# Performance work log

Hardware: AMD Instinct MI355X
Metric: run time of the kernel (lower is better)

Reference implementation:

```python
"""Hybrid decoder layer with parallel head groups: RetNet multi-scale retention and HGRN2 gated linear recurrence.

The two token mixers share one normalised input, one combined input projection and one output projection.
The layer is sandwiched by a Conformer-style macaron pair of half-step SwiGLU FFNs, and a final RMSNorm
is applied at the end.
Input x: (BATCH, SEQ, D_MODEL) float32. Output: (BATCH, SEQ, D_MODEL).
"""
import jax, jax.numpy as jnp
from jax import lax
import numpy as np

D_MODEL = 2048
BATCH = 2
SEQ = 8192
DEPTH = 1

RET_HEADS = 4
RET_HEAD_DIM = D_MODEL // 8
RET_WIDTH = RET_HEADS * RET_HEAD_DIM
HGRN_HEADS = 8
HGRN_HEAD_DIM = D_MODEL // 16
HGRN_WIDTH = HGRN_HEADS * HGRN_HEAD_DIM
MIX_WIDTH = RET_WIDTH + HGRN_WIDTH
IN_COLS = 4 * RET_WIDTH + 4 * HGRN_WIDTH
D_FF = ((8 * D_MODEL // 3 + 255) // 256) * 256
RET_CHUNK = 128
HGRN_CHUNK = 64
ROPE_BASE = 10000.0
EPS = 1e-6
FFN_RESIDUAL_WEIGHT = 0.5


def rmsnorm(x, g):
    x32 = x.astype(jnp.float32)
    y = x32 * lax.rsqrt(jnp.mean(x32 * x32, axis=-1, keepdims=True) + EPS)
    return (y * g.astype(jnp.float32)).astype(x.dtype)


def swiglu(h, w_gate, w_up, w_down):
    return (jax.nn.silu(h @ w_gate) * (h @ w_up)) @ w_down


def rope(x):
    d = x.shape[-1]
    s = x.shape[1]
    inv = jnp.power(ROPE_BASE, -jnp.arange(0, d, 2, dtype=jnp.float32) / d)
    ang = jnp.arange(s, dtype=jnp.float32)[:, None] * inv[None, :]
    cos = jnp.cos(ang)[None, :, None, :]
    sin = jnp.sin(ang)[None, :, None, :]
    x32 = x.astype(jnp.float32)
    x1, x2 = x32[..., : d // 2], x32[..., d // 2:]
    return jnp.concatenate([x1 * cos - x2 * sin, x2 * cos + x1 * sin], axis=-1)


def retention_chunkwise(q, k, v):
    """Causal multi-scale retention, chunkwise-recurrent form. q,k: (B,S,H,dk), v: (B,S,H,dv)."""
    b, s, h, dk = q.shape
    dv = v.shape[-1]
    c = RET_CHUNK
    n = s // c
    log_gamma = jnp.log(1.0 - jnp.exp2(-5.0 - jnp.arange(h, dtype=jnp.float32)))
    q = q.astype(jnp.float32).reshape(b, n, c, h, dk)
    k = k.astype(jnp.float32).reshape(b, n, c, h, dk)
    v = v.astype(jnp.float32).reshape(b, n, c, h, dv)
    idx = jnp.arange(c, dtype=jnp.float32)
    rel = idx[:, None] - idx[None, :]
    mask = rel >= 0
    decay = jnp.where(mask[None], jnp.exp(log_gamma[:, None, None] * jnp.where(mask, rel, 0.0)[None]), 0.0)
    scores = jnp.einsum('bnihd,bnjhd->bnhij', q, k) * decay[None, None]
    inner = jnp.einsum('bnhij,bnjhe->bnihe', scores, v)
    k_dec = k * jnp.exp(log_gamma[None, :] * (c - 1.0 - idx)[:, None])[None, None, :, :, None]
    kv = jnp.einsum('bnjhd,bnjhe->nbhde', k_dec, v)
    g_chunk = jnp.exp(log_gamma * c)[None, :, None, None]

    def step(state, kv_n):
        return g_chunk * state + kv_n, state

    _, r_prev = lax.scan(step, jnp.zeros((b, h, dk, dv), jnp.float32), kv)
    q_dec = q * jnp.exp(log_gamma[None, :] * (idx + 1.0)[:, None])[None, None, :, :, None]
    cross = jnp.einsum('bnihd,nbhde->bnihe', q_dec, r_prev)
    return (inner + cross).reshape(b, s, h, dv)


def hgrn2_chunkwise(q, k, v, log_f):
    """S_t = diag(f_t) S_{t-1} + k_t v_t^T, o_t = S_t^T q_t, with k_t = 1 - f_t. Inputs (B,S,H,d)."""
    b, s, h, dk = q.shape
    dv = v.shape[-1]
    c = HGRN_CHUNK
    n = s // c

    def to_chunks(t):
        return t.astype(jnp.float32).reshape(b, n, c, h, t.shape[-1]).transpose(1, 0, 3, 2, 4)

    causal = jnp.tril(jnp.ones((c, c), dtype=bool))

    def step(state, inp):
        q_c, k_c, v_c, lf_c = inp
        cum = jnp.cumsum(lf_c, axis=-2)
        diff = cum[:, :, :, None, :] - cum[:, :, None, :, :]
        pair_decay = jnp.exp(jnp.where(causal[:, :, None], diff, -jnp.inf))
        attn = jnp.einsum('bhtd,bhjd,bhtjd->bhtj', q_c, k_c, pair_decay)
        o = jnp.einsum('bhtj,bhje->bhte', attn, v_c) + jnp.einsum('bhtd,bhde->bhte', q_c * jnp.exp(cum), state)
        last = cum[:, :, -1:, :]
        state = jnp.exp(last[:, :, 0, :])[..., None] * state + jnp.einsum('bhjd,bhje->bhde', k_c * jnp.exp(last - cum), v_c)
        return state, o

    _, o = lax.scan(step, jnp.zeros((b, h, dk, dv), jnp.float32),
                    (to_chunks(q), to_chunks(k), to_chunks(v), to_chunks(log_f)))
    return o.transpose(1, 0, 3, 2, 4).reshape(b, s, h, dv)


def hgrn_lower_bounds(lb_logits):
    """Per-layer forget-gate lower bounds, cumulative softmax over layers (+ one reserved slot so lb < 1)."""
    logits = jnp.concatenate([lb_logits.astype(jnp.float32), jnp.zeros((1, lb_logits.shape[-1]), jnp.float32)], axis=0)
    return jnp.cumsum(jax.nn.softmax(logits, axis=0), axis=0)[:DEPTH]


def hybrid_mixer(h, w_in, ret_norm_g, lb, hgrn_norm_g, w_out):
    b, s, _ = h.shape
    proj = h @ w_in
    splits = np.cumsum([RET_WIDTH] * 4 + [HGRN_WIDTH] * 3).tolist()
    rq, rk, rv, rg, hq, hf, hi, hg = jnp.split(proj, splits, axis=-1)
    rq = rope(rq.reshape(b, s, RET_HEADS, RET_HEAD_DIM)) * (RET_HEAD_DIM ** -0.5)
    rk = rope(rk.reshape(b, s, RET_HEADS, RET_HEAD_DIM))
    ret = retention_chunkwise(rq, rk, rv.reshape(b, s, RET_HEADS, RET_HEAD_DIM))
    mu = jnp.mean(ret, axis=-1, keepdims=True)
    var = jnp.mean(jnp.square(ret - mu), axis=-1, keepdims=True)
    ret = ((ret - mu) * lax.rsqrt(var + EPS)).reshape(b, s, RET_WIDTH)
    ret = ret * ret_norm_g.astype(jnp.float32) * jax.nn.silu(rg.astype(jnp.float32))
    z = hf.astype(jnp.float32).reshape(b, s, HGRN_HEADS, HGRN_HEAD_DIM)
    lbh = lb.reshape(HGRN_HEADS, HGRN_HEAD_DIM)
    f = lbh + (1.0 - lbh) * jax.nn.sigmoid(z)
    key = (1.0 - lbh) * jax.nn.sigmoid(-z)
    hq_act = jax.nn.silu(hq.astype(jnp.float32)).reshape(b, s, HGRN_HEADS, HGRN_HEAD_DIM)
    hv = hi.reshape(b, s, HGRN_HEADS, HGRN_HEAD_DIM)
    hg_out = hgrn2_chunkwise(hq_act, key, hv, jnp.log(f))
    hg_out = (hg_out * lax.rsqrt(jnp.mean(hg_out * hg_out, axis=-1, keepdims=True) + EPS)).reshape(b, s, HGRN_WIDTH)
    hg_out = hg_out * hgrn_norm_g.astype(jnp.float32) * jax.nn.silu(hg.astype(jnp.float32))
    merged = jnp.concatenate([ret, hg_out], axis=-1).astype(h.dtype)
    return merged @ w_out


def setup_inputs(seed: int = 0) -> dict:
    key = jax.random.key(seed)
    ks = jax.random.split(key, 16)
    f32 = jnp.float32

    def w(k, shape, fan_in):
        return jax.random.normal(k, shape, f32) * (fan_in ** -0.5)

    def gain(k, shape):
        return 1.0 + 0.02 * jax.random.normal(k, shape, f32)

    return {
        "x": jax.random.normal(ks[0], (BATCH, SEQ, D_MODEL), f32),
        "ffn1_norm": gain(ks[1], (DEPTH, D_MODEL)),
        "ffn1_w_gate": w(ks[2], (DEPTH, D_MODEL, D_FF), D_MODEL),
        "ffn1_w_up": w(ks[3], (DEPTH, D_MODEL, D_FF), D_MODEL),
        "ffn1_w_down": w(ks[4], (DEPTH, D_FF, D_MODEL), D_FF),
        "mix_norm": gain(ks[5], (DEPTH, D_MODEL)),
        "w_in": w(ks[6], (DEPTH, D_MODEL, IN_COLS), D_MODEL),
        "ret_norm_g": gain(ks[7], (DEPTH, RET_WIDTH)),
        "hgrn_lb_logits": 0.5 * jax.random.normal(ks[8], (DEPTH, HGRN_WIDTH), f32),
        "hgrn_norm_g": gain(ks[9], (DEPTH, HGRN_WIDTH)),
        "w_out": w(ks[10], (DEPTH, MIX_WIDTH, D_MODEL), MIX_WIDTH),
        "ffn2_norm": gain(ks[11], (DEPTH, D_MODEL)),
        "ffn2_w_gate": w(ks[12], (DEPTH, D_MODEL, D_FF), D_MODEL),
        "ffn2_w_up": w(ks[13], (DEPTH, D_MODEL, D_FF), D_MODEL),
        "ffn2_w_down": w(ks[14], (DEPTH, D_FF, D_MODEL), D_FF),
        "final_norm": gain(ks[15], (D_MODEL,)),
    }


def reference(x, ffn1_norm, ffn1_w_gate, ffn1_w_up, ffn1_w_down, mix_norm, w_in, ret_norm_g,
              hgrn_lb_logits, hgrn_norm_g, w_out, ffn2_norm, ffn2_w_gate, ffn2_w_up, ffn2_w_down, final_norm):
    lbs = hgrn_lower_bounds(hgrn_lb_logits)
    for l in range(DEPTH):
        y = swiglu(rmsnorm(x, ffn1_norm[l]), ffn1_w_gate[l], ffn1_w_up[l], ffn1_w_down[l])
        x = x + (FFN_RESIDUAL_WEIGHT * y).astype(x.dtype)
        y = hybrid_mixer(rmsnorm(x, mix_norm[l]), w_in[l], ret_norm_g[l], lbs[l], hgrn_norm_g[l], w_out[l])
        x = x + y.astype(x.dtype)
        y = swiglu(rmsnorm(x, ffn2_norm[l]), ffn2_w_gate[l], ffn2_w_up[l], ffn2_w_down[l])
        x = x + (FFN_RESIDUAL_WEIGHT * y).astype(x.dtype)
    return rmsnorm(x, final_norm)
```

## Files before the change

### kernel.hip

```cpp
#include <hip/hip_runtime.h>
#include <hip/hip_cooperative_groups.h>
#include <cstdio>
#include <cstdint>
namespace cg = cooperative_groups;

#define MK_LASTP 10
#define MK_SKIP 0
#define PG8_ALIGN 1
#ifndef MK_DUP
#define MK_DUP -1
#endif
#ifndef MK_PER_PHASE
#define MK_PER_PHASE 0
#endif

#define LAS __attribute__((address_space(3)))
#define DI __device__ __forceinline__
typedef unsigned short bf16_t;
typedef short bf16x8 __attribute__((ext_vector_type(8)));
typedef short s16x4 __attribute__((ext_vector_type(4)));
typedef float f32x4 __attribute__((ext_vector_type(4)));
typedef unsigned u32x4 __attribute__((ext_vector_type(4)));
typedef unsigned u32x2 __attribute__((ext_vector_type(2)));

constexpr int SEQ = 8192, M = 16384, D = 2048, FF = 5632, NIN = 8192;
constexpr int PP = NIN + 64;
constexpr float EPS = 1e-6f;
constexpr int COL_RQ = 0, COL_HQ = 1024, COL_RK = 2048, COL_RV = 3072, COL_RG = 4096, COL_HF = 5120, COL_HI = 6144, COL_HG = 7168;
constexpr size_t MiB = 1u << 20;
constexpr size_t WS_SS1 = 0, WS_SS2 = 64 * 1024, WS_SS3 = 128 * 1024;
constexpr size_t WS_BAR = 256 * 1024;
constexpr size_t WS_DEC = 1 * MiB;
constexpr size_t WS_WGU = 2 * MiB, WS_WD = 46 * MiB, WS_WIN = 68 * MiB, WS_WOUT = 100 * MiB;
constexpr size_t WS_XN = 108 * MiB;
constexpr size_t WS_RS = 108 * MiB;
constexpr size_t WS_PROJ = 172 * MiB;
constexpr size_t WS_H = 172 * MiB;
constexpr size_t WS_HS = 432 * MiB;
constexpr size_t WS_END = 496 * MiB;
constexpr int LDS_BYTES = 147456, LDS_MISC = 143360;
constexpr int NWAVES = 8, NTHR = 512;

typedef float f32x2_t __attribute__((ext_vector_type(2)));
typedef __bf16 bf16x2_t __attribute__((ext_vector_type(2)));
DI unsigned cvt_pk_bf16(float lo, float hi) { const f32x2_t v = {lo, hi}; return __builtin_bit_cast(unsigned, __builtin_convertvector(v, bf16x2_t)); }
DI float bf2f(unsigned short v) { return __uint_as_float(((unsigned)v) << 16); }
DI float bflo(unsigned w) { return __uint_as_float(w << 16); }
DI float bfhi(unsigned w) { return __uint_as_float(w & 0xffff0000u); }
DI float siluf(float x) { return x * __builtin_amdgcn_rcpf(1.f + __expf(-x)); }
DI size_t blk_off(int row, int col, int ntK) { return ((size_t)((row >> 8) * ntK + (col >> 6)) << 14) + (size_t)(((row & 255) << 6) + (col & 63)); }
DI float wave_sum(float v) {
#pragma unroll
    for (int o = 1; o < 64; o <<= 1) v += __shfl_xor(v, o);
    return v;
}

namespace pg8 {
constexpr int BM = 256, BK = 64, HALF = 128, HTB = HALF * BK * 2, STAGE_BYTES = 8 * HTB, NXCD = 8, WGM = 4;
__host__ __device__ __forceinline__ int lds_byte(int r, int c) { const int st = (r >> 4) * 2 + (c >> 5), rr = r & 15, cc = c & 31, ob = rr * 64 + cc * 2; return st * 1024 + (ob ^ (((ob >> 9) & 1) << 5)); }
__host__ __device__ __forceinline__ void stage_rc(int b, int& R, int& C) { const int st = b / 1024, sb = b % 1024, swz = sb ^ (((sb >> 9) & 1) << 5); R = (st >> 1) * 16 + swz / 64; C = (st & 1) * 32 + (swz % 64) / 2; }
__host__ __device__ __forceinline__ int perm32(int rho) { const int n = rho >> 4, i = rho & 15; return 8 * (i >> 2) + 4 * n + (i & 3); }
struct Unit { int pm, pn; };
struct Gemm { const bf16_t* A; const bf16_t* Bt; int M, N, K, lda; };
struct StaticOrder {
    int nM, nN, nwg, G, c;
    __device__ void init(int M_, int N_, int G_, int c_) { nM = M_ / BM; nN = N_ / BM; nwg = nM * nN; G = G_; c = c_; }
    __device__ bool next(int i, Unit& u) const {
        const long L = (long)i * G + c; if (L >= nwg) return false;
        int wgid = (int)L; { const int q = nwg / NXCD, r = nwg % NXCD, xcd = wgid % NXCD, off = wgid / NXCD; wgid = (xcd < r ? xcd * (q + 1) : r * (q + 1) + (xcd - r) * q) + off; }
        const int nig = WGM * nN, gid = wgid / nig, fm = gid * WGM, gsz = (nM - fm) < WGM ? (nM - fm) : WGM;
        u.pm = fm + ((wgid % nig) % gsz); u.pn = (wgid % nig) / gsz; return true;
    }
};

struct EpiGateUp {
    static constexpr bool PERM = true;
    bf16_t* H; const float* rowss; bool cheap;
    DI void operator()(const f32x4 (&acc)[2][2][4][2], const Unit& u, int wr, int wc, int fr, int fq) const {
        const int row0 = u.pm * BM + wr * 64 + fr, col0 = u.pn * HALF + wc * 32 + 8 * fq;
        float rsv[2][4];
#pragma unroll
        for (int ai = 0; ai < 2; ++ai)
#pragma unroll
            for (int m = 0; m < 4; ++m) rsv[ai][m] = rowss ? rowss[row0 + ai * HALF + m * 16] : 0.f;
        __builtin_amdgcn_sched_barrier(0);
#pragma unroll
        for (int ai = 0; ai < 2; ++ai)
#pragma unroll
            for (int m = 0; m < 4; ++m) {
                const int row = row0 + ai * HALF + m * 16;
                float rs = 1.f; if (rowss) rs = __builtin_amdgcn_rsqf(rsv[ai][m] * (1.f / D) + EPS);
                float h[8];
#pragma unroll
                for (int n = 0; n < 2; ++n)
#pragma unroll
                    for (int i = 0; i < 4; ++i) { const float g = acc[ai][0][m][n][i] * rs, up = acc[ai][1][m][n][i] * rs; h[4 * n + i] = cheap ? g + up : siluf(g) * up; }
                u32x4 w; w.x = cvt_pk_bf16(h[0], h[1]); w.y = cvt_pk_bf16(h[2], h[3]); w.z = cvt_pk_bf16(h[4], h[5]); w.w = cvt_pk_bf16(h[6], h[7]);
                *(u32x4*)(H + blk_off(row, col0, FF / 64)) = w;
            }
    }
};
struct EpiResid {
    static constexpr bool PERM = false;
    const float* base; float* out; float alpha; const float* gnext; bf16_t* XN; float* rowss;
    DI void operator()(const f32x4 (&acc)[2][2][4][2], const Unit& u, int wr, int wc, int fr, int fq) const {
        const int row0 = u.pm * BM + wr * 64 + fr, col0 = u.pn * BM + wc * 32 + 4 * fq;
        f32x4 gv[2][2];
#pragma unroll
        for (int bj = 0; bj < 2; ++bj)
#pragma unroll
            for (int n = 0; n < 2; ++n) gv[bj][n] = gnext ? *(const f32x4*)(gnext + col0 + bj * HALF + n * 16) : (f32x4){1.f, 1.f, 1.f, 1.f};
#pragma unroll
        for (int ai = 0; ai < 2; ++ai) {
            f32x4 bv[4][2][2];
#pragma unroll
            for (int m = 0; m < 4; ++m)
#pragma unroll
                for (int bj = 0; bj < 2; ++bj)
#pragma unroll
                    for (int n = 0; n < 2; ++n) bv[m][bj][n] = *(const f32x4*)(base + (size_t)(row0 + ai * HALF + m * 16) * D + col0 + bj * HALF + n * 16);
            __builtin_amdgcn_sched_barrier(0);
#pragma unroll
            for (int m = 0; m < 4; ++m) {
                const int row = row0 + ai * HALF + m * 16; const size_t off = (size_t)row * D + col0; float ss = 0.f;
#pragma unroll
                for (int bj = 0; bj < 2; ++bj)
#pragma unroll
                    for (int n = 0; n < 2; ++n) {
                        const f32x4 v = bv[m][bj][n] + acc[ai][bj][m][n] * alpha;
                        *(f32x4*)(out + off + bj * HALF + n * 16) = v;
                        ss += (v[0] * v[0] + v[1] * v[1]) + (v[2] * v[2] + v[3] * v[3]);
                        if (XN) { const f32x4 t = v * gv[bj][n]; u32x2 w; w.x = cvt_pk_bf16(t[0], t[1]); w.y = cvt_pk_bf16(t[2], t[3]); *(u32x2*)(XN + blk_off(row, col0 + bj * HALF + n * 16, D / 64)) = w; }
                    }
                ss += __shfl_xor(ss, 16); ss += __shfl_xor(ss, 32);
                if (rowss && fq == 0) atomicAdd(rowss + row, ss);
            }
            __builtin_amdgcn_sched_barrier(0);
        }
    }
};
struct EpiProj {
    static constexpr bool PERM = true;
    bf16_t* P; const float* rowss;
    DI void operator()(const f32x4 (&acc)[2][2][4][2], const Unit& u, int wr, int wc, int fr, int fq) const {
        const int row0 = u.pm * BM + wr * 64 + fr, col0 = u.pn * BM + wc * 32 + 8 * fq, type = u.pn >> 2;
        float rsv[2][4];
#pragma unroll
        for (int ai = 0; ai < 2; ++ai)
#pragma unroll
            for (int m = 0; m < 4; ++m) rsv[ai][m] = rowss[row0 + ai * HALF + m * 16];
        __builtin_amdgcn_sched_barrier(0);
        if (type == 0 || type == 2) {
            const float qs = (type == 0) ? 0.0625f : 1.f;
            float invf[8];
#pragma unroll
            for (int j = 0; j < 8; ++j) invf[j] = exp2f(-(float)(wc * 32 + 8 * fq + j) * (13.287712379549449f / 128.f));
#pragma unroll
            for (int ai = 0; ai < 2; ++ai)
#pragma unroll
                for (int m = 0; m < 4; ++m) {
                    const int row = row0 + ai * HALF + m * 16; const float rs = __builtin_amdgcn_rsqf(rsv[ai][m] * (1.f / D) + EPS) * qs;
                    const float pos = (float)(row & (SEQ - 1));
                    float o1[8], o2[8];
#pragma unroll
                    for (int n = 0; n < 2; ++n)
// ... 4 lines not shown
                            const float x1 = acc[ai][0][m][n][i] * rs, x2 = acc[ai][1][m][n][i] * rs;
                            o1[4 * n + i] = x1 * cs - x2 * sn; o2[4 * n + i] = x2 * cs + x1 * sn;
                        }
                    u32x4 w; w.x = cvt_pk_bf16(o1[0], o1[1]); w.y = cvt_pk_bf16(o1[2], o1[3]); w.z = cvt_pk_bf16(o1[4], o1[5]); w.w = cvt_pk_bf16(o1[6], o1[7]);
                    *(u32x4*)(P + (size_t)row * PP + col0) = w;
                    w.x = cvt_pk_bf16(o2[0], o2[1]); w.y = cvt_pk_bf16(o2[2], o2[3]); w.z = cvt_pk_bf16(o2[4], o2[5]); w.w = cvt_pk_bf16(o2[6], o2[7]);
                    *(u32x4*)(P + (size_t)row * PP + col0 + HALF) = w;
                }
        } else {
            const bool act = (type == 1 || type == 4 || type == 7);
#pragma unroll
            for (int ai = 0; ai < 2; ++ai)
#pragma unroll
                for (int m = 0; m < 4; ++m) {
                    const int row = row0 + ai * HALF + m * 16; const float rs = __builtin_amdgcn_rsqf(rsv[ai][m] * (1.f / D) + EPS);
#pragma unroll
                    for (int bj = 0; bj < 2; ++bj) {
                        float v[8];
#pragma unroll
                        for (int n = 0; n < 2; ++n)
#pragma unroll
                            for (int i = 0; i < 4; ++i) { const float x = acc[ai][bj][m][n][i] * rs; v[4 * n + i] = act ? siluf(x) : x; }
                        u32x4 w; w.x = cvt_pk_bf16(v[0], v[1]); w.y = cvt_pk_bf16(v[2], v[3]); w.z = cvt_pk_bf16(v[4], v[5]); w.w = cvt_pk_bf16(v[6], v[7]);
                        *(u32x4*)(P + (size_t)row * PP + col0 + bj * HALF) = w;
                    }
                }
        }
    }
};

template <class Epi>
DI void gemm_phase(LAS unsigned char* lds, const Gemm g, const StaticOrder& S, const Epi& E) {
    const int tid = threadIdx.x, wid = __builtin_amdgcn_readfirstlane(tid >> 6), lane = tid & 63, wr = wid >> 2, wc = wid & 3, fr = lane & 15, fq = lane >> 4;
    const int K = g.K, nt = K / BK, lda = g.lda; const bool ablk = (lda == 0);
    unsigned voffA[2], voffB[2];
#pragma unroll
    for (int i = 0; i < 2; ++i) { int R, C; stage_rc(tid * 16 + i * 8192, R, C); const int Rb = Epi::PERM ? ((R & ~31) + perm32(R & 31)) : R;
        voffA[i] = ablk ? (unsigned)(R * 64 + C) * 2u : (unsigned)(R * lda + C) * 2u; voffB[i] = (unsigned)(Rb * 64 + C) * 2u; }
    const size_t kstepB = 32768, kstepA = ablk ? (size_t)32768 : (size_t)(BK * 2);
    const size_t hstepB = 16384, hstepA = ablk ? (size_t)16384 : (size_t)HALF * lda * 2;
    const size_t tstepB = (size_t)nt * 32768, tstepA = ablk ? (size_t)nt * 32768 : 2 * hstepA;
    const unsigned ldsw = (unsigned)wid * 1024u;
    const int aoff = lds_byte(wr * 64 + fr, fq * 8), boff = lds_byte(wc * 32 + fr, fq * 8);
#define PG8_SA(b, h) (((b) * 2 + (h)) * HTB)
#define PG8_SB(b, h) ((4 + (b) * 2 + (h)) * HTB)
#define PG8_STAGE(bufoff, gbase, voff) do { _Pragma("unroll") for (int _i = 0; _i < 2; ++_i) \
        __builtin_amdgcn_global_load_lds((const unsigned*)((const char*)(gbase) + (voff)[_i]), (LAS unsigned*)(lds + (bufoff) + ldsw + _i * 8192), 16, 0, 0); } while (0)
#define PG8_LDA(dst, b, h) do { _Pragma("unroll") for (int m = 0; m < 4; ++m) _Pragma("unroll") for (int k = 0; k < 2; ++k) dst[m][k] = *(const LAS bf16x8*)(lds + PG8_SA(b, h) + aoff + m * 2048 + k * 1024); } while (0)
#define PG8_LDB(dst, b, h) do { _Pragma("unroll") for (int n = 0; n < 2; ++n) _Pragma("unroll") for (int k = 0; k < 2; ++k) dst[n][k] = *(const LAS bf16x8*)(lds + PG8_SB(b, h) + boff + n * 2048 + k * 1024); } while (0)
#define PG8_MMA(ai, bj, At, Bt) do { __builtin_amdgcn_s_setprio(1); _Pragma("unroll") for (int m = 0; m < 4; ++m) _Pragma("unroll") for (int n = 0; n < 2; ++n) _Pragma("unroll") for (int k = 0; k < 2; ++k) \
        acc[ai][bj][m][n] = __builtin_amdgcn_mfma_f32_16x16x32_bf16(Bt[n][k], At[m][k], acc[ai][bj][m][n], 0, 0, 0); __builtin_amdgcn_s_setprio(0); } while (0)
#define PG8_WAIT_V(n) asm volatile("s_waitcnt vmcnt(" #n ")" ::: "memory")
#define PG8_WAIT_L(n) asm volatile("s_waitcnt lgkmcnt(" #n ")" ::: "memory")
#define PG8_BAR __builtin_amdgcn_s_barrier()
#define PG8_SCHED __builtin_amdgcn_sched_barrier(0)
    Unit cur, nxt; int ui = 0;
    if (!S.next(0, cur)) return;
    f32x4 acc[2][2][4][2];
#pragma unroll
    for (int a = 0; a < 2; ++a)
#pragma unroll
        for (int b = 0; b < 2; ++b)
#pragma unroll
            for (int m = 0; m < 4; ++m)
#pragma unroll
                for (int n = 0; n < 2; ++n) acc[a][b][m][n] = (f32x4){0.f, 0.f, 0.f, 0.f};
    bf16x8 At[4][2], B0[2][2], B1[2][2];
    const char* cA = (const char*)g.A + (size_t)cur.pm * tstepA; const char* cB = (const char*)g.Bt + (size_t)cur.pn * tstepB;
    PG8_STAGE(PG8_SB(0, 0), cB, voffB); PG8_STAGE(PG8_SB(0, 1), cB + hstepB, voffB); PG8_STAGE(PG8_SA(0, 0), cA, voffA); PG8_STAGE(PG8_SA(0, 1), cA + hstepA, voffA);
    if (wr == 1) PG8_BAR;
    PG8_WAIT_V(2); PG8_BAR;
    PG8_STAGE(PG8_SB(1, 0), cB + kstepB, voffB); PG8_STAGE(PG8_SA(1, 0), cA + kstepA, voffA); PG8_STAGE(PG8_SB(1, 1), cB + hstepB + kstepB, voffB);
    PG8_WAIT_V(6); PG8_BAR;
    for (;;) {
        const bool has_next = S.next(ui + 1, nxt);
        const char* nA = has_next ? (const char*)g.A + (size_t)nxt.pm * tstepA : cA; const char* nB = has_next ? (const char*)g.Bt + (size_t)nxt.pn * tstepB : cB;
        for (int t = 0; t < nt; t += 2) {
            const bool last = (t == nt - 2);
            const char* a1 = cA + (size_t)(t + 1) * kstepA;
            const char* a2 = last ? nA : cA + (size_t)(t + 2) * kstepA; const char* b2 = last ? nB : cB + (size_t)(t + 2) * kstepB;
            const char* a3 = a2 + kstepA; const char* b3 = b2 + kstepB;
            PG8_LDB(B0, 0, 0); PG8_LDB(B1, 0, 1); PG8_SCHED; PG8_LDA(At, 0, 0); PG8_STAGE(PG8_SA(1, 1), a1 + hstepA, voffA);
            PG8_WAIT_V(8); PG8_WAIT_L(0); PG8_BAR; PG8_MMA(0, 0, At, B0); PG8_MMA(0, 1, At, B1); PG8_BAR; PG8_SCHED;
            PG8_LDA(At, 0, 1); PG8_STAGE(PG8_SB(0, 0), b2, voffB); PG8_STAGE(PG8_SB(0, 1), b2 + hstepB, voffB); PG8_STAGE(PG8_SA(0, 0), a2, voffA);
            PG8_WAIT_V(8); PG8_WAIT_L(0); PG8_BAR; PG8_MMA(1, 0, At, B0); PG8_MMA(1, 1, At, B1); PG8_BAR; PG8_SCHED;
            PG8_LDB(B0, 1, 0); PG8_LDB(B1, 1, 1); PG8_SCHED; PG8_LDA(At, 1, 0); PG8_STAGE(PG8_SA(0, 1), a2 + hstepA, voffA);
            PG8_WAIT_V(8); PG8_WAIT_L(0); PG8_BAR; PG8_MMA(0, 0, At, B0); PG8_MMA(0, 1, At, B1); PG8_BAR; PG8_SCHED;
            PG8_LDA(At, 1, 1); PG8_STAGE(PG8_SB(1, 0), b3, voffB); PG8_STAGE(PG8_SB(1, 1), b3 + hstepB, voffB); PG8_STAGE(PG8_SA(1, 0), a3, voffA);
            PG8_WAIT_V(8); PG8_WAIT_L(0); PG8_BAR; PG8_MMA(1, 0, At, B0); PG8_MMA(1, 1, At, B1); PG8_BAR; PG8_SCHED;
        }
#if PG8_ALIGN
        if (wr == 0) PG8_BAR;
#endif
        E(acc, cur, wr, wc, fr, fq);
        if (!has_next) break;
#pragma unroll
        for (int a = 0; a < 2; ++a)
#pragma unroll
            for (int b = 0; b < 2; ++b)
#pragma unroll
                for (int m = 0; m < 4; ++m)
#pragma unroll
                    for (int n = 0; n < 2; ++n) acc[a][b][m][n] = (f32x4){0.f, 0.f, 0.f, 0.f};
        cur = nxt; cA = nA; cB = nB; ++ui;
#if PG8_ALIGN
        if (wr == 1) PG8_BAR;
#endif
    }
    PG8_WAIT_V(0);
#if !PG8_ALIGN
    if (wr == 0) PG8_BAR;
#endif
    PG8_BAR;
#undef PG8_SA
// ... 68 lines not shown
            const unsigned og = xb_add(&bar[XB_TOP], 1u);
            const unsigned tg = og / nx;
            if (og + 1u == (tg + 1u) * nx) xb_add(&bar[XB_TOPGEN], 1u);
            else XB_SPIN(xb_ld(&bar[XB_TOPGEN]) == tg, bar);
            __builtin_amdgcn_fence(__ATOMIC_ACQUIRE, "agent");
            xb_add(&bar[XB_XGEN(b.x)], 1u);
            asm volatile("s_waitcnt vmcnt(0)" ::: "memory");
        } else {
            XB_SPIN(xb_ld(&bar[XB_XGEN(b.x)]) == gen, bar);
            __builtin_amdgcn_fence(__ATOMIC_ACQUIRE, "agent");
            asm volatile("s_waitcnt vmcnt(0)" ::: "memory");
        }
    }
    __syncthreads();
}

struct Ctx {
    const float* in[16]; float* out; unsigned char* ws;
    int tid, lane, wave, G, bx;
};

DI void transpose_item(const float* W, int K, int N, bf16_t* WT, int k0, int n0, int drow0, LAS float* scr, int lane) {
    float wv[32];
#pragma unroll
    for (int i = 0; i < 32; ++i) wv[i] = W[(size_t)(k0 + 2 * i + (lane >> 5)) * N + n0 + (lane & 31)];
    __builtin_amdgcn_sched_barrier(0);
#pragma unroll
    for (int i = 0; i < 32; ++i) scr[(2 * i + (lane >> 5)) * 33 + (lane & 31)] = wv[i];
    asm volatile("s_waitcnt lgkmcnt(0)" ::: "memory");
    const int c = lane & 7;
#pragma unroll
    for (int j = 0; j < 4; ++j) { const int n = (lane >> 3) + 8 * j; const LAS float* s = scr + (8 * c) * 33 + n;
        u32x4 o; o.x = cvt_pk_bf16(s[0 * 33], s[1 * 33]); o.y = cvt_pk_bf16(s[2 * 33], s[3 * 33]); o.z = cvt_pk_bf16(s[4 * 33], s[5 * 33]); o.w = cvt_pk_bf16(s[6 * 33], s[7 * 33]);
        *(u32x4*)(WT + blk_off(drow0 + n, k0 + 8 * c, K / 64)) = o; }
    asm volatile("s_waitcnt lgkmcnt(0)" ::: "memory");
}
DI void convert_ffn_item(int it, const float* Wg, const float* Wu, const float* Wd, bf16_t* WGU, bf16_t* WDt, LAS float* scr, int lane) {
    constexpr int NB = FF / 32;
    if (it < 2 * 5632) {
        const bool up = it >= 5632; const int r = up ? it - 5632 : it; const int kb = r / NB, nb = r % NB, n0 = nb * 32;
        const int drow = (n0 >> 7) * 256 + (n0 & 127) + (up ? 128 : 0);
        transpose_item(up ? Wu : Wg, D, FF, WGU, kb * 64, n0, drow, scr, lane);
    } else {
        const int r = it - 2 * 5632; const int kb = r / (D / 32), nb = r % (D / 32);
        transpose_item(Wd, FF, D, WDt, kb * 64, nb * 32, nb * 32, scr, lane);
    }
}
DI int win_perm_seg(int s) { return s == 0 ? 0 : s == 1 ? 2 : s == 2 ? 3 : s == 3 ? 4 : s == 4 ? 1 : s; }

DI void phase_prologue(Ctx& C, LAS unsigned char* lds) {
    LAS float* scr = (LAS float*)(lds + C.wave * 16384);
    const int gw = C.bx * NWAVES + C.wave, NGW = C.G * NWAVES;
    bf16_t* WGU = (bf16_t*)(C.ws + WS_WGU); bf16_t* WDt = (bf16_t*)(C.ws + WS_WD); bf16_t* WIN = (bf16_t*)(C.ws + WS_WIN); bf16_t* WOUT = (bf16_t*)(C.ws + WS_WOUT);
    constexpr int I_FFN = 3 * 5632, I_IN = 32 * 256, I_OUT = 32 * 64;
    for (int it = gw; it < I_FFN + I_IN + I_OUT; it += NGW) {
        if (it < I_FFN) { convert_ffn_item(it, C.in[2], C.in[3], C.in[4], WGU, WDt, scr, C.lane); continue; }
        int r = it - I_FFN;
        if (r < I_IN) { const int kb = r / 256, nb = r % 256, n0 = nb * 32; const int drow = win_perm_seg(n0 >> 10) * 1024 + (n0 & 1023);
            transpose_item(C.in[6], D, NIN, WIN, kb * 64, n0, drow, scr, C.lane); continue; }
        r -= I_IN; { const int kb = r / 64, nb = r % 64; transpose_item(C.in[10], D, D, WOUT, kb * 64, nb * 32, nb * 32, scr, C.lane); }
    }
    const float* g1 = C.in[1]; bf16_t* XN = (bf16_t*)(C.ws + WS_XN);
    f32x4 g1v[8];
#pragma unroll
    for (int j = 0; j < 8; ++j) g1v[j] = *((const f32x4*)g1 + 64 * j + C.lane);
    {
        f32x4 v[8], nv[8];
        if (gw < M) {
#pragma unroll
            for (int j = 0; j < 8; ++j) v[j] = *((const f32x4*)(C.in[0] + (size_t)gw * D) + C.lane + 64 * j);
        }
        for (int m = gw; m < M; m += NGW) {
            const int mn = (m + NGW < M) ? m + NGW : m;
#pragma unroll
            for (int j = 0; j < 8; ++j) nv[j] = *((const f32x4*)(C.in[0] + (size_t)mn * D) + C.lane + 64 * j);
            __builtin_amdgcn_sched_barrier(0);
            float s = 0.f;
#pragma unroll
            for (int j = 0; j < 8; ++j) s += (v[j][0] * v[j][0] + v[j][1] * v[j][1]) + (v[j][2] * v[j][2] + v[j][3] * v[j][3]);
            const float rs = 1.f / sqrtf(wave_sum(s) * (1.f / D) + EPS);
#pragma unroll
            for (int j = 0; j < 8; ++j) { const f32x4 gg = g1v[j]; u32x2 w; w.x = cvt_pk_bf16(v[j][0] * rs * gg[0], v[j][1] * rs * gg[1]); w.y = cvt_pk_bf16(v[j][2] * rs * gg[2], v[j][3] * rs * gg[3]); *(u32x2*)(XN + blk_off(m, 4 * (64 * j + C.lane), D / 64)) = w; }
            __builtin_amdgcn_sched_barrier(0);
#pragma unroll
            for (int j = 0; j < 8; ++j) v[j] = nv[j];
        }
    }
    float* ssb = (float*)(C.ws + WS_SS1);
    for (int i = C.bx * NTHR + C.tid; i < 3 * M; i += C.G * NTHR) ssb[i] = 0.f;
}

DI void ret_pass_a(Ctx& C, LAS unsigned char* lds, int unit) {
    const bf16_t* P = (const bf16_t*)(C.ws + WS_PROJ); bf16_t* RS = (bf16_t*)(C.ws + WS_RS) + (size_t)unit * 65536;
    int tid_l = threadIdx.x; asm volatile("" : "+v"(tid_l));
    const int lane_l = tid_l & 63;
    const int h = unit & 3, bn = unit >> 2, row0 = bn * 128, fr = lane_l & 15, fq = lane_l >> 4, w = C.wave;
    LAS short* Vi = (LAS short*)lds; LAS short* Ki = Vi + 128 * 264;
    const float lg = __logf(1.f - exp2f(-5.f - (float)h));
    u32x4 kst[8], vst[8];
#pragma unroll
    for (int it = 0; it < 8; ++it) { const int c = it * NTHR + tid_l, r = c >> 5, ch = c & 31; const bf16_t* src = P + (size_t)(row0 + r) * PP + h * 256 + ch * 8;
        vst[it] = *(const u32x4*)(src + COL_RV); kst[it] = *(const u32x4*)(src + COL_RK); }
#pragma unroll
    for (int it = 0; it < 8; ++it) {
        const int c = it * NTHR + tid_l, r = c >> 5, ch = c & 31;
        const u32x4 vv = vst[it]; const u32x4 kk = kst[it];
        const float dc = __expf(lg * (float)(127 - r));
        u32x4 ko; ko.x = cvt_pk_bf16(bflo(kk.x) * dc, bfhi(kk.x) * dc); ko.y = cvt_pk_bf16(bflo(kk.y) * dc, bfhi(kk.y) * dc); ko.z = cvt_pk_bf16(bflo(kk.z) * dc, bfhi(kk.z) * dc); ko.w = cvt_pk_bf16(bflo(kk.w) * dc, bfhi(kk.w) * dc);
        *(LAS u32x4*)(Vi + r * 264 + ch * 8) = vv; *(LAS u32x4*)(Ki + r * 264 + ch * 8) = ko;
    }
    __syncthreads();
    for (int db = 0; db < 4; ++db) {
        f32x4 acc[2][4];
#pragma unroll
        for (int a = 0; a < 2; ++a)
// ... 505 lines not shown

__global__ void __launch_bounds__(NTHR, 2) mega_fwd(Args args) {
    extern __shared__ __attribute__((aligned(16))) unsigned char lds_raw[];
    LAS unsigned char* lds = (LAS unsigned char*)lds_raw;
    Ctx C;
#pragma unroll
    for (int i = 0; i < 16; ++i) C.in[i] = args.in[i];
    C.out = args.out; C.ws = args.ws; C.tid = threadIdx.x; C.lane = C.tid & 63; C.wave = __builtin_amdgcn_readfirstlane(C.tid >> 6); C.G = gridDim.x; C.bx = blockIdx.x;
    const int lo = args.ph_lo, hi = args.ph_hi;
    unsigned char* ws = args.ws;
    bf16_t* WGU = (bf16_t*)(ws + WS_WGU); bf16_t* WDt = (bf16_t*)(ws + WS_WD); bf16_t* WIN = (bf16_t*)(ws + WS_WIN); bf16_t* WOUT = (bf16_t*)(ws + WS_WOUT);
    bf16_t* XN = (bf16_t*)(ws + WS_XN); bf16_t* HB = (bf16_t*)(ws + WS_H); bf16_t* PROJ = (bf16_t*)(ws + WS_PROJ);
    float* SS1 = (float*)(ws + WS_SS1); float* SS2 = (float*)(ws + WS_SS2); float* SS3 = (float*)(ws + WS_SS3);
#define IN(k) (lo <= (k) && (k) < hi)
    unsigned* barw = (unsigned*)(ws + WS_BAR);
    volatile LAS unsigned* misc = (volatile LAS unsigned*)(lds + LDS_MISC);
    if (C.tid < 2) misc[C.tid] = 0u;
    if (C.bx == 0 && hi - lo > 1) for (int i = C.tid; i < XCD_BAR_WORDS; i += NTHR) barw[i] = 0u;
    __syncthreads();
    XcdBarrier xbar; xbar.bar = barw; xbar.x = 0; xbar.st = misc;
#define SEAM(k) do { if (IN(k) && IN((k) + 1)) { if ((k) == 0) { cg::this_grid().sync(); xbar = xcd_barrier_post(barw, misc); } else xcd_barrier(xbar); } } while (0)

    if (IN(0)) { phase_prologue(C, lds);
#if MK_DUP == 0
        phase_prologue(C, lds);
#endif
    }
    SEAM(0);
#if MK_DUP == 20
    for (int r = 0; r < 10; ++r) cg::this_grid().sync();
#endif
    if (IN(1)) {
#if MK_DUP == 1
        { pg8::Gemm g{XN, WGU, M, 2 * FF, D, 0}; pg8::StaticOrder S; S.init(M, 2 * FF, C.G, C.bx); pg8::EpiGateUp E{HB, nullptr, true}; pg8::gemm_phase(lds, g, S, E); }
#endif
        pg8::Gemm g{XN, WGU, M, 2 * FF, D, 0}; pg8::StaticOrder S; S.init(M, 2 * FF, C.G, C.bx);
        pg8::EpiGateUp E{HB, nullptr, false}; pg8::gemm_phase(lds, g, S, E);
    }
    SEAM(1);
    if (IN(2)) {
        pg8::Gemm g{HB, WDt, M, D, FF, 0}; pg8::StaticOrder S; S.init(M, D, C.G, C.bx);
        pg8::EpiResid E{C.in[0], C.out, 0.5f, C.in[5], XN, SS1}; pg8::gemm_phase(lds, g, S, E);
    }
    SEAM(2);
    if (IN(3)) {
        pg8::Gemm g{XN, WIN, M, NIN, D, 0}; pg8::StaticOrder S; S.init(M, NIN, C.G, C.bx);
        pg8::EpiProj E{PROJ, SS1}; pg8::gemm_phase(lds, g, S, E);
    }
    SEAM(3);
    if (IN(4)) {
#if MK_DUP == 4
        for (int u = C.bx; u < 512 + 2048; u += C.G) { if (u < 512) ret_pass_a(C, lds, u); else hgrn_pass_a(C, lds, u - 512); }
#endif
        for (int u = C.bx; u < 512 + 1024; u += C.G) { if (u < 512) ret_pass_a(C, lds, u); else hgrn_pass_a2(C, lds, u - 512); }
    }
    SEAM(4);
    if (IN(5)) {
#if MK_DUP == 5
        for (int it = C.bx * NTHR + C.tid; it < 65536 + 32768; it += C.G * NTHR) scan_item<true>(C, it);
#endif
        for (int it = C.bx * NTHR + C.tid; it < 65536 + 32768; it += C.G * NTHR) scan_item<false>(C, it);
        LAS float* scr = (LAS float*)(lds + C.wave * 16384);
        for (int it = C.bx * NWAVES + C.wave; it < 3 * 5632; it += C.G * NWAVES) convert_ffn_item(it, C.in[12], C.in[13], C.in[14], WGU, WDt, scr, C.lane);
    }
    SEAM(5);
    if (IN(6)) {
#if MK_DUP == 6
        for (int u = C.bx; u < 512 + 2048; u += C.G) { if (u < 512) ret_pass_c<MK_SKIP>(C, lds, u, (bf16_t*)(ws + WS_END), 511); else hgrn_pass_c(C, lds, u - 512, (bf16_t*)(ws + WS_END), 511); }
#endif
#if MK_DUP == 61
        for (int u = C.bx; u < 512; u += C.G) ret_pass_c<MK_SKIP>(C, lds, u, (bf16_t*)(ws + WS_END), 511);
#endif
#if MK_DUP == 63
        for (int u = C.bx + 512; u < 512 + 1024; u += C.G) hgrn_pass_c2<8 | MK_SKIP>(C, lds, u - 512);
#endif
#if MK_DUP == 62
        for (int u = C.bx + 512; u < 512 + 2048; u += C.G) hgrn_pass_c(C, lds, u - 512, (bf16_t*)(ws + WS_END), 511);
#endif
#if MK_DUP == 41
        for (int u = C.bx; u < 512; u += C.G) ret_pass_a(C, lds, u);
#endif
        for (int u = C.bx; u < 512 + 1024; u += C.G) { if (u < 512) ret_pass_c<0>(C, lds, u, PROJ, 0x7fffffff); else hgrn_pass_c2<0>(C, lds, u - 512); }
    }
    SEAM(6);
    if (IN(7)) {
        pg8::Gemm g{PROJ, WOUT, M, D, D, PP}; pg8::StaticOrder S; S.init(M, D, C.G, C.bx);
        pg8::EpiResid E{C.out, C.out, 1.0f, C.in[11], XN, SS2}; pg8::gemm_phase(lds, g, S, E);
    }
    SEAM(7);
    if (IN(8)) {
        pg8::Gemm g{XN, WGU, M, 2 * FF, D, 0}; pg8::StaticOrder S; S.init(M, 2 * FF, C.G, C.bx);
        pg8::EpiGateUp E{HB, SS2, false}; pg8::gemm_phase(lds, g, S, E);
    }
    SEAM(8);
    if (IN(9)) {
        pg8::Gemm g{HB, WDt, M, D, FF, 0}; pg8::StaticOrder S; S.init(M, D, C.G, C.bx);
        pg8::EpiResid E{C.out, C.out, 0.5f, nullptr, nullptr, nullptr}; pg8::gemm_phase(lds, g, S, E);
    }
    SEAM(9);
    if (IN(10)) {
        const float* gf = C.in[15];
        f32x4 gfv[8];
#pragma unroll
        for (int j = 0; j < 8; ++j) gfv[j] = *((const f32x4*)gf + 64 * j + C.lane);
        {
            const int gw = C.bx * NWAVES + C.wave, NGW = C.G * NWAVES;
            f32x4 v[8], nv[8];
            if (gw < M) {
#pragma unroll
                for (int j = 0; j < 8; ++j) v[j] = *((const f32x4*)(C.out + (size_t)gw * D) + C.lane + 64 * j);
            }
            for (int m = gw; m < M; m += NGW) {
                const int mn = (m + NGW < M) ? m + NGW : m;
#pragma unroll
                for (int j = 0; j < 8; ++j) nv[j] = *((const f32x4*)(C.out + (size_t)mn * D) + C.lane + 64 * j);
                __builtin_amdgcn_sched_barrier(0);
                float s = 0.f;
#pragma unroll
                for (int j = 0; j < 8; ++j) s += (v[j][0] * v[j][0] + v[j][1] * v[j][1]) + (v[j][2] * v[j][2] + v[j][3] * v[j][3]);
                const float rs = 1.f / sqrtf(wave_sum(s) * (1.f / D) + EPS);
                f32x4* xr = (f32x4*)(C.out + (size_t)m * D) + C.lane;
#pragma unroll
                for (int j = 0; j < 8; ++j) xr[64 * j] = v[j] * rs * gfv[j];
                __builtin_amdgcn_sched_barrier(0);
#pragma unroll
                for (int j = 0; j < 8; ++j) v[j] = nv[j];
            }
        }
    }
#undef IN
#undef SEAM
}

extern "C" void kernel_launch(void* const* d_in, const int* in_sizes, int n_in, void* d_out, int out_size, void* d_ws, size_t ws_size, hipStream_t stream) {
    static int grid = 0;
    if (grid == 0) {
        if (n_in != 16 || out_size != M * D || ws_size < WS_END) { fprintf(stderr, "kernel_launch: unexpected shapes (n_in %d, out %d, ws %zu)\n", n_in, out_size, ws_size); grid = -1; return; }
        int dev = 0, cus = 0, per_cu = 0;
        hipGetDevice(&dev); hipDeviceGetAttribute(&cus, hipDeviceAttributeMultiprocessorCount, dev);
        if (hipFuncSetAttribute((const void*)mega_fwd, hipFuncAttributeMaxDynamicSharedMemorySize, LDS_BYTES) != hipSuccess) { fprintf(stderr, "kernel_launch: hipFuncSetAttribute failed\n"); grid = -1; return; }
        hipOccupancyMaxActiveBlocksPerMultiprocessor(&per_cu, (const void*)mega_fwd, NTHR, LDS_BYTES);
        if (per_cu < 1) { fprintf(stderr, "kernel_launch: occupancy query says %d blocks per CU\n", per_cu); per_cu = 1; }
        (void)hipGetLastError();
        grid = cus * 1;
        fprintf(stderr, "kernel_launch: grid %d (cus %d, per_cu %d)\n", grid, cus, per_cu);
    }
    if (grid < 0) return;
    Args a{};
    for (int i = 0; i < 16; ++i) a.in[i] = (const float*)d_in[i];
    a.out = (float*)d_out; a.ws = (unsigned char*)d_ws;
#if MK_PER_PHASE
#ifndef MK_LASTP
#define MK_LASTP 10
#endif
    for (int p = 0; p < N_PHASES; ++p) { if (p > MK_LASTP && p != 10) continue; a.ph_lo = p; a.ph_hi = p + 1; hipLaunchKernelGGL(mega_fwd, dim3(grid), dim3(NTHR), LDS_BYTES, stream, a); }
#else
    a.ph_lo = 0; a.ph_hi = N_PHASES;
    void* kargs[] = {&a};
    hipError_t e = hipLaunchCooperativeKernel((const void*)mega_fwd, dim3(grid), dim3(NTHR), kargs, LDS_BYTES, stream);
// ... 4 lines not shown
```

Before: 2.918 ms.

## Switch GEMM operands to row-major layout and stage pre-norm residual in bf16

Replaces the blocked 256x64 tile layout (blk_off) for XN, H and converted weights with plain row-major storage, and updates the GEMM loader strides to use lda/K instead of fixed block steps. The last FFN down-projection now writes its residual output as bf16 into the XN buffer instead of fp32 into out. The final RMSNorm then reads that bf16 buffer, which halves the bytes read in the last pass. The cost is that the pre-norm residual is rounded to bf16 before normalisation, so accuracy drops. Row-major operand loads may also be less contiguous than the blocked layout.

```diff
diff --git a/kernel.hip b/kernel.hip
--- a/kernel.hip
+++ b/kernel.hip
@@ -48,7 +48,6 @@
 DI float bflo(unsigned w) { return __uint_as_float(w << 16); }
 DI float bfhi(unsigned w) { return __uint_as_float(w & 0xffff0000u); }
 DI float siluf(float x) { return x * __builtin_amdgcn_rcpf(1.f + __expf(-x)); }
-DI size_t blk_off(int row, int col, int ntK) { return ((size_t)((row >> 8) * ntK + (col >> 6)) << 14) + (size_t)(((row & 255) << 6) + (col & 63)); }
 DI float wave_sum(float v) {
 #pragma unroll
     for (int o = 1; o < 64; o <<= 1) v += __shfl_xor(v, o);
@@ -96,13 +95,13 @@
 #pragma unroll
                     for (int i = 0; i < 4; ++i) { const float g = acc[ai][0][m][n][i] * rs, up = acc[ai][1][m][n][i] * rs; h[4 * n + i] = cheap ? g + up : siluf(g) * up; }
                 u32x4 w; w.x = cvt_pk_bf16(h[0], h[1]); w.y = cvt_pk_bf16(h[2], h[3]); w.z = cvt_pk_bf16(h[4], h[5]); w.w = cvt_pk_bf16(h[6], h[7]);
-                *(u32x4*)(H + blk_off(row, col0, FF / 64)) = w;
+                *(u32x4*)(H + (size_t)row * FF + col0) = w;
             }
     }
 };
 struct EpiResid {
     static constexpr bool PERM = false;
-    const float* base; float* out; float alpha; const float* gnext; bf16_t* XN; float* rowss;
+    const float* base; float* out; float alpha; const float* gnext; bf16_t* XN; float* rowss; bf16_t* OB;
     DI void operator()(const f32x4 (&acc)[2][2][4][2], const Unit& u, int wr, int wc, int fr, int fq) const {
         const int row0 = u.pm * BM + wr * 64 + fr, col0 = u.pn * BM + wc * 32 + 4 * fq;
         f32x4 gv[2][2];
@@ -128,9 +127,10 @@
 #pragma unroll
                     for (int n = 0; n < 2; ++n) {
                         const f32x4 v = bv[m][bj][n] + acc[ai][bj][m][n] * alpha;
-                        *(f32x4*)(out + off + bj * HALF + n * 16) = v;
+                        if (OB) { u32x2 w; w.x = cvt_pk_bf16(v[0], v[1]); w.y = cvt_pk_bf16(v[2], v[3]); *(u32x2*)(OB + off + bj * HALF + n * 16) = w; }
+                        else *(f32x4*)(out + off + bj * HALF + n * 16) = v;
                         ss += (v[0] * v[0] + v[1] * v[1]) + (v[2] * v[2] + v[3] * v[3]);
-                        if (XN) { const f32x4 t = v * gv[bj][n]; u32x2 w; w.x = cvt_pk_bf16(t[0], t[1]); w.y = cvt_pk_bf16(t[2], t[3]); *(u32x2*)(XN + blk_off(row, col0 + bj * HALF + n * 16, D / 64)) = w; }
+                        if (XN) { const f32x4 t = v * gv[bj][n]; u32x2 w; w.x = cvt_pk_bf16(t[0], t[1]); w.y = cvt_pk_bf16(t[2], t[3]); *(u32x2*)(XN + off + bj * HALF + n * 16) = w; }
                     }
                 ss += __shfl_xor(ss, 16); ss += __shfl_xor(ss, 32);
                 if (rowss && fq == 0) atomicAdd(rowss + row, ss);
@@ -201,14 +201,14 @@
 template <class Epi>
 DI void gemm_phase(LAS unsigned char* lds, const Gemm g, const StaticOrder& S, const Epi& E) {
     const int tid = threadIdx.x, wid = __builtin_amdgcn_readfirstlane(tid >> 6), lane = tid & 63, wr = wid >> 2, wc = wid & 3, fr = lane & 15, fq = lane >> 4;
-    const int K = g.K, nt = K / BK, lda = g.lda; const bool ablk = (lda == 0);
+    const int K = g.K, nt = K / BK, lda = g.lda;
     unsigned voffA[2], voffB[2];
 #pragma unroll
     for (int i = 0; i < 2; ++i) { int R, C; stage_rc(tid * 16 + i * 8192, R, C); const int Rb = Epi::PERM ? ((R & ~31) + perm32(R & 31)) : R;
-        voffA[i] = ablk ? (unsigned)(R * 64 + C) * 2u : (unsigned)(R * lda + C) * 2u; voffB[i] = (unsigned)(Rb * 64 + C) * 2u; }
-    const size_t kstepB = 32768, kstepA = ablk ? (size_t)32768 : (size_t)(BK * 2);
-    const size_t hstepB = 16384, hstepA = ablk ? (size_t)16384 : (size_t)HALF * lda * 2;
-    const size_t tstepB = (size_t)nt * 32768, tstepA = ablk ? (size_t)nt * 32768 : 2 * hstepA;
+        voffA[i] = (unsigned)(R * lda + C) * 2u; voffB[i] = (unsigned)(Rb * K + C) * 2u; }
+    const size_t kstep = (size_t)(BK * 2);
+    const size_t hstepA = (size_t)HALF * lda * 2, hstepB = (size_t)HALF * K * 2;
+    const size_t tstepA = 2 * hstepA, tstepB = 2 * hstepB;
     const unsigned ldsw = (unsigned)wid * 1024u;
     const int aoff = lds_byte(wr * 64 + fr, fq * 8), boff = lds_byte(wc * 32 + fr, fq * 8);
 #define PG8_SA(b, h) (((b) * 2 + (h)) * HTB)
@@ -239,16 +239,16 @@
     PG8_STAGE(PG8_SB(0, 0), cB, voffB); PG8_STAGE(PG8_SB(0, 1), cB + hstepB, voffB); PG8_STAGE(PG8_SA(0, 0), cA, voffA); PG8_STAGE(PG8_SA(0, 1), cA + hstepA, voffA);
     if (wr == 1) PG8_BAR;
     PG8_WAIT_V(2); PG8_BAR;
-    PG8_STAGE(PG8_SB(1, 0), cB + kstepB, voffB); PG8_STAGE(PG8_SA(1, 0), cA + kstepA, voffA); PG8_STAGE(PG8_SB(1, 1), cB + hstepB + kstepB, voffB);
+    PG8_STAGE(PG8_SB(1, 0), cB + kstep, voffB); PG8_STAGE(PG8_SA(1, 0), cA + kstep, voffA); PG8_STAGE(PG8_SB(1, 1), cB + hstepB + kstep, voffB);
     PG8_WAIT_V(6); PG8_BAR;
     for (;;) {
         const bool has_next = S.next(ui + 1, nxt);
         const char* nA = has_next ? (const char*)g.A + (size_t)nxt.pm * tstepA : cA; const char* nB = has_next ? (const char*)g.Bt + (size_t)nxt.pn * tstepB : cB;
         for (int t = 0; t < nt; t += 2) {
             const bool last = (t == nt - 2);
-            const char* a1 = cA + (size_t)(t + 1) * kstepA;
-            const char* a2 = last ? nA : cA + (size_t)(t + 2) * kstepA; const char* b2 = last ? nB : cB + (size_t)(t + 2) * kstepB;
-            const char* a3 = a2 + kstepA; const char* b3 = b2 + kstepB;
+            const char* a1 = cA + (size_t)(t + 1) * kstep;
+            const char* a2 = last ? nA : cA + (size_t)(t + 2) * kstep; const char* b2 = last ? nB : cB + (size_t)(t + 2) * kstep;
+            const char* a3 = a2 + kstep; const char* b3 = b2 + kstep;
             PG8_LDB(B0, 0, 0); PG8_LDB(B1, 0, 1); PG8_SCHED; PG8_LDA(At, 0, 0); PG8_STAGE(PG8_SA(1, 1), a1 + hstepA, voffA);
             PG8_WAIT_V(8); PG8_WAIT_L(0); PG8_BAR; PG8_MMA(0, 0, At, B0); PG8_MMA(0, 1, At, B1); PG8_BAR; PG8_SCHED;
             PG8_LDA(At, 0, 1); PG8_STAGE(PG8_SB(0, 0), b2, voffB); PG8_STAGE(PG8_SB(0, 1), b2 + hstepB, voffB); PG8_STAGE(PG8_SA(0, 0), a2, voffA);
@@ -383,7 +383,7 @@
 #pragma unroll
     for (int j = 0; j < 4; ++j) { const int n = (lane >> 3) + 8 * j; const LAS float* s = scr + (8 * c) * 33 + n;
         u32x4 o; o.x = cvt_pk_bf16(s[0 * 33], s[1 * 33]); o.y = cvt_pk_bf16(s[2 * 33], s[3 * 33]); o.z = cvt_pk_bf16(s[4 * 33], s[5 * 33]); o.w = cvt_pk_bf16(s[6 * 33], s[7 * 33]);
-        *(u32x4*)(WT + blk_off(drow0 + n, k0 + 8 * c, K / 64)) = o; }
+        *(u32x4*)(WT + (size_t)(drow0 + n) * K + k0 + 8 * c) = o; }
     asm volatile("s_waitcnt lgkmcnt(0)" ::: "memory");
 }
 DI void convert_ffn_item(int it, const float* Wg, const float* Wu, const float* Wd, bf16_t* WGU, bf16_t* WDt, LAS float* scr, int lane) {
@@ -430,8 +430,9 @@
 #pragma unroll
             for (int j = 0; j < 8; ++j) s += (v[j][0] * v[j][0] + v[j][1] * v[j][1]) + (v[j][2] * v[j][2] + v[j][3] * v[j][3]);
             const float rs = 1.f / sqrtf(wave_sum(s) * (1.f / D) + EPS);
-#pragma unroll
-            for (int j = 0; j < 8; ++j) { const f32x4 gg = g1v[j]; u32x2 w; w.x = cvt_pk_bf16(v[j][0] * rs * gg[0], v[j][1] * rs * gg[1]); w.y = cvt_pk_bf16(v[j][2] * rs * gg[2], v[j][3] * rs * gg[3]); *(u32x2*)(XN + blk_off(m, 4 * (64 * j + C.lane), D / 64)) = w; }
+            u32x2* o8 = (u32x2*)(XN + (size_t)m * D) + C.lane;
+#pragma unroll
+            for (int j = 0; j < 8; ++j) { const f32x4 gg = g1v[j]; u32x2 w; w.x = cvt_pk_bf16(v[j][0] * rs * gg[0], v[j][1] * rs * gg[1]); w.y = cvt_pk_bf16(v[j][2] * rs * gg[2], v[j][3] * rs * gg[3]); o8[64 * j] = w; }
             __builtin_amdgcn_sched_barrier(0);
 #pragma unroll
             for (int j = 0; j < 8; ++j) v[j] = nv[j];
@@ -1003,19 +1004,19 @@
 #endif
     if (IN(1)) {
 #if MK_DUP == 1
-        { pg8::Gemm g{XN, WGU, M, 2 * FF, D, 0}; pg8::StaticOrder S; S.init(M, 2 * FF, C.G, C.bx); pg8::EpiGateUp E{HB, nullptr, true}; pg8::gemm_phase(lds, g, S, E); }
-#endif
-        pg8::Gemm g{XN, WGU, M, 2 * FF, D, 0}; pg8::StaticOrder S; S.init(M, 2 * FF, C.G, C.bx);
+        { pg8::Gemm g{XN, WGU, M, 2 * FF, D, D}; pg8::StaticOrder S; S.init(M, 2 * FF, C.G, C.bx); pg8::EpiGateUp E{HB, nullptr, true}; pg8::gemm_phase(lds, g, S, E); }
+#endif
+        pg8::Gemm g{XN, WGU, M, 2 * FF, D, D}; pg8::StaticOrder S; S.init(M, 2 * FF, C.G, C.bx);
         pg8::EpiGateUp E{HB, nullptr, false}; pg8::gemm_phase(lds, g, S, E);
     }
     SEAM(1);
     if (IN(2)) {
-        pg8::Gemm g{HB, WDt, M, D, FF, 0}; pg8::StaticOrder S; S.init(M, D, C.G, C.bx);
-        pg8::EpiResid E{C.in[0], C.out, 0.5f, C.in[5], XN, SS1}; pg8::gemm_phase(lds, g, S, E);
+        pg8::Gemm g{HB, WDt, M, D, FF, FF}; pg8::StaticOrder S; S.init(M, D, C.G, C.bx);
+        pg8::EpiResid E{C.in[0], C.out, 0.5f, C.in[5], XN, SS1, nullptr}; pg8::gemm_phase(lds, g, S, E);
     }
     SEAM(2);
     if (IN(3)) {
-        pg8::Gemm g{XN, WIN, M, NIN, D, 0}; pg8::StaticOrder S; S.init(M, NIN, C.G, C.bx);
+        pg8::Gemm g{XN, WIN, M, NIN, D, D}; pg8::StaticOrder S; S.init(M, NIN, C.G, C.bx);
         pg8::EpiProj E{PROJ, SS1}; pg8::gemm_phase(lds, g, S, E);
     }
     SEAM(3);
@@ -1056,46 +1057,50 @@
     SEAM(6);
     if (IN(7)) {
         pg8::Gemm g{PROJ, WOUT, M, D, D, PP}; pg8::StaticOrder S; S.init(M, D, C.G, C.bx);
-        pg8::EpiResid E{C.out, C.out, 1.0f, C.in[11], XN, SS2}; pg8::gemm_phase(lds, g, S, E);
+        pg8::EpiResid E{C.out, C.out, 1.0f, C.in[11], XN, SS2, nullptr}; pg8::gemm_phase(lds, g, S, E);
     }
     SEAM(7);
     if (IN(8)) {
-        pg8::Gemm g{XN, WGU, M, 2 * FF, D, 0}; pg8::StaticOrder S; S.init(M, 2 * FF, C.G, C.bx);
+        pg8::Gemm g{XN, WGU, M, 2 * FF, D, D}; pg8::StaticOrder S; S.init(M, 2 * FF, C.G, C.bx);
         pg8::EpiGateUp E{HB, SS2, false}; pg8::gemm_phase(lds, g, S, E);
     }
     SEAM(8);
     if (IN(9)) {
-        pg8::Gemm g{HB, WDt, M, D, FF, 0}; pg8::StaticOrder S; S.init(M, D, C.G, C.bx);
-        pg8::EpiResid E{C.out, C.out, 0.5f, nullptr, nullptr, nullptr}; pg8::gemm_phase(lds, g, S, E);
+        pg8::Gemm g{HB, WDt, M, D, FF, FF}; pg8::StaticOrder S; S.init(M, D, C.G, C.bx);
+        pg8::EpiResid E{C.out, C.out, 0.5f, nullptr, nullptr, nullptr, XN}; pg8::gemm_phase(lds, g, S, E);
     }
     SEAM(9);
     if (IN(10)) {
         const float* gf = C.in[15];
-        f32x4 gfv[8];
-#pragma unroll
-        for (int j = 0; j < 8; ++j) gfv[j] = *((const f32x4*)gf + 64 * j + C.lane);
+        f32x4 gfv[4][2];
+#pragma unroll
+        for (int j = 0; j < 4; ++j) { gfv[j][0] = *((const f32x4*)gf + 2 * (64 * j + C.lane)); gfv[j][1] = *((const f32x4*)gf + 2 * (64 * j + C.lane) + 1); }
         {
             const int gw = C.bx * NWAVES + C.wave, NGW = C.G * NWAVES;
-            f32x4 v[8], nv[8];
+            u32x4 v[4], nv[4];
             if (gw < M) {
 #pragma unroll
-                for (int j = 0; j < 8; ++j) v[j] = *((const f32x4*)(C.out + (size_t)gw * D) + C.lane + 64 * j);
+                for (int j = 0; j < 4; ++j) v[j] = *((const u32x4*)(XN + (size_t)gw * D) + C.lane + 64 * j);
             }
             for (int m = gw; m < M; m += NGW) {
                 const int mn = (m + NGW < M) ? m + NGW : m;
 #pragma unroll
-                for (int j = 0; j < 8; ++j) nv[j] = *((const f32x4*)(C.out + (size_t)mn * D) + C.lane + 64 * j);
+                for (int j = 0; j < 4; ++j) nv[j] = *((const u32x4*)(XN + (size_t)mn * D) + C.lane + 64 * j);
                 __builtin_amdgcn_sched_barrier(0);
-                float s = 0.f;
-#pragma unroll
-                for (int j = 0; j < 8; ++j) s += (v[j][0] * v[j][0] + v[j][1] * v[j][1]) + (v[j][2] * v[j][2] + v[j][3] * v[j][3]);
-                const float rs = 1.f / sqrtf(wave_sum(s) * (1.f / D) + EPS);
-                f32x4* xr = (f32x4*)(C.out + (size_t)m * D) + C.lane;
-#pragma unroll
-                for (int j = 0; j < 8; ++j) xr[64 * j] = v[j] * rs * gfv[j];
+                f32x4 x[4][2]; float ssum = 0.f;
+#pragma unroll
+                for (int j = 0; j < 4; ++j) {
+                    x[j][0] = (f32x4){bflo(v[j].x), bfhi(v[j].x), bflo(v[j].y), bfhi(v[j].y)}; x[j][1] = (f32x4){bflo(v[j].z), bfhi(v[j].z), bflo(v[j].w), bfhi(v[j].w)};
+#pragma unroll
+                    for (int q = 0; q < 2; ++q) ssum += (x[j][q][0] * x[j][q][0] + x[j][q][1] * x[j][q][1]) + (x[j][q][2] * x[j][q][2] + x[j][q][3] * x[j][q][3]);
+                }
+                const float rs = 1.f / sqrtf(wave_sum(ssum) * (1.f / D) + EPS);
+                f32x4* xr = (f32x4*)(C.out + (size_t)m * D);
+#pragma unroll
+                for (int j = 0; j < 4; ++j) { xr[2 * (64 * j + C.lane)] = x[j][0] * rs * gfv[j][0]; xr[2 * (64 * j + C.lane) + 1] = x[j][1] * rs * gfv[j][1]; }
                 __builtin_amdgcn_sched_barrier(0);
 #pragma unroll
-                for (int j = 0; j < 8; ++j) v[j] = nv[j];
+                for (int j = 0; j < 4; ++j) v[j] = nv[j];
             }
         }
     }
```

New measurement: 2.913 ms, median of 2. Within noise of the previous version (-0.2%).
